# Performance work log

Hardware: AMD Instinct MI355X
Metric: run time of the kernel (lower is better)

## Reference

```python
"""Hybrid bidirectional encoder trunk: DEPTH layers, each = [adaLN-modulated RMSNorm -> parallel token mixers
(differential attention with ALiBi | bidirectional HGRN2 | bidirectional GLA) -> per-branch D_MODEL projections merged
by per-channel sigmoid gates -> output projection -> gated residual] then [adaLN-modulated RMSNorm -> squared-ReLU MLP
-> gated residual]; final RMSNorm.

Inputs:  x (BATCH, SEQ, D_MODEL) float32, c (BATCH, D_MODEL) float32 conditioning vector, plus stacked per-layer params.
Output:  (BATCH, SEQ, D_MODEL).
"""
import math
import jax, jax.numpy as jnp
from jax import lax
import numpy as np

D_MODEL = 1024
BATCH = 32
SEQ = 2048
DEPTH = 4

DA_HEADS = 4
DA_HEAD_DIM = 64
DA_V_DIM = 2 * DA_HEAD_DIM
DA_QK_WIDTH = DA_HEADS * 2 * DA_HEAD_DIM
DA_WIDTH = DA_HEADS * DA_V_DIM
Q_BLOCK = 128
HB_HEADS = 4
HB_HEAD_DIM = 64
HB_WIDTH = HB_HEADS * HB_HEAD_DIM
MAX_NEG_LOGIT = 80.0
GC_HEADS = 4
GC_KEY_DIM = 32
GC_VAL_DIM = 64
GC_KEY_WIDTH = GC_HEADS * GC_KEY_DIM
GC_WIDTH = GC_HEADS * GC_VAL_DIM
GC_GATE_RANK = 16
GC_GATE_NORMALIZER = 16.0
CHUNK = 64
N_BRANCH = 3
D_FF = 4 * D_MODEL
N_MOD = 6
EPS = 1e-6

IN_SIZES = (DA_QK_WIDTH, DA_QK_WIDTH, DA_WIDTH,
            HB_WIDTH, HB_WIDTH, HB_WIDTH, HB_WIDTH, HB_WIDTH,
            GC_KEY_WIDTH, GC_KEY_WIDTH, GC_WIDTH, GC_WIDTH,
            GC_GATE_RANK, GC_GATE_RANK,
            N_BRANCH * D_MODEL)
D_IN = (2 * DA_QK_WIDTH + DA_WIDTH + 5 * HB_WIDTH + 2 * GC_KEY_WIDTH + 2 * GC_WIDTH
        + 2 * GC_GATE_RANK + N_BRANCH * D_MODEL)


def rms_norm(x, g):
    xf = x.astype(jnp.float32)
    y = xf * lax.rsqrt(jnp.mean(xf * xf, axis=-1, keepdims=True) + EPS)
    return (y * g.astype(jnp.float32)).astype(x.dtype)


def split_cols(t, sizes):
    offs = np.cumsum(sizes)[:-1].tolist()
    return jnp.split(t, offs, axis=-1)


def to_heads(t, n_heads):
    b, s, w = t.shape
    return t.reshape(b, s, n_heads, w // n_heads).transpose(0, 2, 1, 3)


def from_heads(t):
    b, n, s, h = t.shape
    return t.transpose(0, 2, 1, 3).reshape(b, s, n * h)


def alibi_slopes(n):
    return jnp.array([2.0 ** (-8.0 * (i + 1) / n) for i in range(n)], dtype=jnp.float32)


def diff_attention(q, k, v, lam, slopes):
    """q, k: (B,H,2,S,d); v: (B,H,S,2d). Returns (softmax1 - lam*softmax2) @ v, (B,H,S,2d).
    Both maps carry the symmetric ALiBi penalty -m_h*|t-s|; queries are swept in Q_BLOCK blocks."""
    b, h, _, s, d = q.shape
    nb = s // Q_BLOCK
    scale = d ** -0.5
    q_blocks = jnp.moveaxis(q.reshape(b, h, 2, nb, Q_BLOCK, d), 3, 0)
    starts = jnp.arange(nb, dtype=jnp.int32) * Q_BLOCK
    key_pos = jnp.arange(s, dtype=jnp.int32)

    def one_block(args):
        qb, start = args
        scores = jnp.einsum('bhiqd,bhikd->bhiqk', qb, k).astype(jnp.float32) * scale
        q_pos = start + jnp.arange(Q_BLOCK, dtype=jnp.int32)
        dist = jnp.abs(q_pos[:, None] - key_pos[None, :]).astype(jnp.float32)
        scores = scores - slopes[:, None, None, None] * dist
        p = jax.nn.softmax(scores, axis=-1)
        w = p[:, :, 0] - lam * p[:, :, 1]
        return jnp.einsum('bhqk,bhkv->bhqv', w.astype(v.dtype), v)

    out = lax.map(one_block, (q_blocks, starts))
    return jnp.moveaxis(out, 0, 2).reshape(b, h, s, v.shape[-1])


def chunk_scan(q, k, v, log_a):
    """Gated linear recurrence S_t = diag(a_t) S_{t-1} + k_t v_t^T, o_t = S_t^T q_t, in chunkwise form.
    q, k, log_a: (B,H,S,dk); v: (B,H,S,dv). Returns (B,H,S,dv) float32."""
    b, h, s, dk = q.shape
    dv = v.shape[-1]
    nc = s // CHUNK

    def to_chunks(t):
        return jnp.moveaxis(t.astype(jnp.float32).reshape(b, h, nc, CHUNK, t.shape[-1]), 2, 0)

    causal_in_chunk = jnp.tril(jnp.ones((CHUNK, CHUNK), dtype=bool))[:, :, None]

    def step(state, inp):
        qc, kc, vc, ac = inp
        cum = jnp.cumsum(ac, axis=2)
        o_inter = jnp.einsum('bhtk,bhkv->bhtv', qc * jnp.exp(cum), state)
        diff = cum[:, :, :, None, :] - cum[:, :, None, :, :]
        decay = jnp.where(causal_in_chunk, jnp.exp(jnp.where(causal_in_chunk, diff, 0.0)), 0.0)
        scores = jnp.einsum('bhtk,bhsk,bhtsk->bhts', qc, kc, decay)
        o_intra = jnp.einsum('bhts,bhsv->bhtv', scores, vc)
        last = cum[:, :, -1:, :]
        new_state = jnp.exp(last[:, :, 0, :])[..., None] * state + jnp.einsum(
            'bhsk,bhsv->bhkv', kc * jnp.exp(last - cum), vc)
        return new_state, o_inter + o_intra

    state0 = jnp.zeros((b, h, dk, dv), jnp.float32)
    _, o = lax.scan(step, state0, (to_chunks(q), to_chunks(k), to_chunks(v), to_chunks(log_a)))
    return jnp.moveaxis(o, 0, 2).reshape(b, h, s, dv)


def bidir_scan(q, k_fwd, k_bwd, v, la_fwd, la_bwd):
    """Forward scan + backward scan (separate decays / keys per direction), summed."""
    flip = lambda t: jnp.flip(t, axis=2)
    fwd = chunk_scan(q, k_fwd, v, la_fwd)
    bwd = flip(chunk_scan(flip(q), flip(k_bwd), flip(v), flip(la_bwd)))
    return (fwd + bwd).astype(q.dtype)


def mixer_diff_attn(q_cols, k_cols, v_cols, lam_params, subln_g, layer_idx):
    b, s, _ = q_cols.shape

    def qk_heads(t):
        return t.reshape(b, s, DA_HEADS, 2, DA_HEAD_DIM).transpose(0, 2, 3, 1, 4)

    q = qk_heads(q_cols)
    k = qk_heads(k_cols)
    v = to_heads(v_cols, DA_HEADS)
    lam_init = 0.8 - 0.6 * math.exp(-0.3 * layer_idx)
    lp = lam_params.astype(jnp.float32)
    lam = jnp.exp(jnp.sum(lp[0] * lp[1])) - jnp.exp(jnp.sum(lp[2] * lp[3])) + lam_init
    o = diff_attention(q, k, v, lam, alibi_slopes(DA_HEADS))
    o = rms_norm(o, subln_g) * (1.0 - lam_init)
    return from_heads(o)


def mixer_hgrn2(q_cols, f_fwd_cols, f_bwd_cols, i_cols, g_cols, lower_bound, norm_g):
    """lower_bound: (2, HB_WIDTH) forget-gate lower bounds (fwd, bwd) for this layer."""
    q = jax.nn.silu(to_heads(q_cols, HB_HEADS)) * HB_HEAD_DIM ** -0.5
    v = to_heads(i_cols, HB_HEADS)

    def forget(cols, lb):
        z = to_heads(cols, HB_HEADS).astype(jnp.float32)
        lbh = lb.reshape(HB_HEADS, 1, HB_HEAD_DIM)
        log_f = jax.nn.log_sigmoid(z) + jnp.log1p(lbh * jnp.exp(jnp.minimum(-z, MAX_NEG_LOGIT)))
        k = (1.0 - lbh) * jax.nn.sigmoid(-z)
        return k, log_f

    k_f, la_f = forget(f_fwd_cols, lower_bound[0])
    k_b, la_b = forget(f_bwd_cols, lower_bound[1])
    o = rms_norm(bidir_scan(q, k_f, k_b, v, la_f, la_b), norm_g)
    return from_heads(o) * jax.nn.silu(g_cols)


def mixer_gla(q_cols, k_cols, v_cols, g_cols, lr_fwd, lr_bwd, gate_w2, gate_b, norm_g):
    q = to_heads(q_cols, GC_HEADS) * GC_KEY_DIM ** -0.5
    k = to_heads(k_cols, GC_HEADS)
    v = to_heads(v_cols, GC_HEADS)

    def log_decay(lr, w2, bias):
        z = (jnp.einsum('bsr,rk->bsk', lr, w2) + bias).astype(jnp.float32)
        return to_heads(jax.nn.log_sigmoid(z) / GC_GATE_NORMALIZER, GC_HEADS)

    la_f = log_decay(lr_fwd, gate_w2[0], gate_b[0])
    la_b = log_decay(lr_bwd, gate_w2[1], gate_b[1])
    o = rms_norm(bidir_scan(q, k, k, v, la_f, la_b), norm_g)
    return from_heads(o) * jax.nn.silu(g_cols)


def setup_inputs(seed: int = 0) -> dict:
    key = jax.random.key(seed)
    ks = jax.random.split(key, 21)
    nrm = lambda k, shape, scale: jax.random.normal(k, shape, jnp.float32) * scale
    gain = lambda k, shape: 1.0 + 0.05 * jax.random.normal(k, shape, jnp.float32)
    return {
        "x": nrm(ks[0], (BATCH, SEQ, D_MODEL), 1.0),
        "c": nrm(ks[1], (BATCH, D_MODEL), 1.0),
        "ada_w": nrm(ks[2], (DEPTH, D_MODEL, N_MOD * D_MODEL), 0.5 * D_MODEL ** -0.5),
        "ada_b": nrm(ks[3], (DEPTH, N_MOD * D_MODEL), 0.02),
        "norm_mix_g": gain(ks[4], (DEPTH, D_MODEL)),
        "norm_mlp_g": gain(ks[5], (DEPTH, D_MODEL)),
        "w_in": nrm(ks[6], (DEPTH, D_MODEL, D_IN), D_MODEL ** -0.5),
        "diff_lambda": nrm(ks[7], (DEPTH, 4, DA_HEAD_DIM), 0.1),
        "diff_subln_g": gain(ks[8], (DEPTH, DA_V_DIM)),
        "hgrn_lb_logits": nrm(ks[9], (DEPTH, 2, HB_WIDTH), 0.1),
        "hgrn_norm_g": gain(ks[10], (DEPTH, HB_HEAD_DIM)),
        "gla_gate_w2": nrm(ks[11], (DEPTH, 2, GC_GATE_RANK, GC_KEY_WIDTH), GC_GATE_RANK ** -0.5),
        "gla_gate_b": nrm(ks[12], (DEPTH, 2, GC_KEY_WIDTH), 0.1),
        "gla_norm_g": gain(ks[13], (DEPTH, GC_VAL_DIM)),
        "w_up_a": nrm(ks[14], (DEPTH, DA_WIDTH, D_MODEL), DA_WIDTH ** -0.5),
        "w_up_b": nrm(ks[15], (DEPTH, HB_WIDTH, D_MODEL), HB_WIDTH ** -0.5),
        "w_up_c": nrm(ks[16], (DEPTH, GC_WIDTH, D_MODEL), GC_WIDTH ** -0.5),
        "w_out": nrm(ks[17], (DEPTH, D_MODEL, D_MODEL), D_MODEL ** -0.5),
        "mlp_w1": nrm(ks[18], (DEPTH, D_MODEL, D_FF), D_MODEL ** -0.5),
        "mlp_w2": nrm(ks[19], (DEPTH, D_FF, D_MODEL), D_FF ** -0.5),
        "final_norm_g": gain(ks[20], (D_MODEL,)),
    }


def reference(x, c, ada_w, ada_b, norm_mix_g, norm_mlp_g, w_in, diff_lambda, diff_subln_g,
              hgrn_lb_logits, hgrn_norm_g, gla_gate_w2, gla_gate_b, gla_norm_g,
              w_up_a, w_up_b, w_up_c, w_out, mlp_w1, mlp_w2, final_norm_g):
    lb_w = jax.nn.softmax(hgrn_lb_logits.astype(jnp.float32), axis=0)
    lower_bounds = jnp.cumsum(lb_w, axis=0) - lb_w[0:1]
    cond = jax.nn.silu(c)
    for l in range(DEPTH):
        mod = cond @ ada_w[l] + ada_b[l]
        sh_m, sc_m, gt_m, sh_f, sc_f, gt_f = [t[:, None, :] for t in jnp.split(mod, N_MOD, axis=-1)]

        h = rms_norm(x, norm_mix_g[l]) * (1.0 + sc_m) + sh_m
        proj = jnp.einsum('bsd,de->bse', h, w_in[l])
        (a_q, a_k, a_v, b_q, b_ff, b_fb, b_i, b_g,
         c_q, c_k, c_v, c_g, c_lrf, c_lrb, gates) = split_cols(proj, IN_SIZES)
        o_a = mixer_diff_attn(a_q, a_k, a_v, diff_lambda[l], diff_subln_g[l], l)
        o_b = mixer_hgrn2(b_q, b_ff, b_fb, b_i, b_g, lower_bounds[l], hgrn_norm_g[l])
        o_c = mixer_gla(c_q, c_k, c_v, c_g, c_lrf, c_lrb, gla_gate_w2[l], gla_gate_b[l], gla_norm_g[l])
        g_a, g_b, g_c = jnp.split(jax.nn.sigmoid(gates), N_BRANCH, axis=-1)
        merged = g_a * (o_a @ w_up_a[l]) + g_b * (o_b @ w_up_b[l]) + g_c * (o_c @ w_up_c[l])
        x = x + gt_m * (merged @ w_out[l])

        h = rms_norm(x, norm_mlp_g[l]) * (1.0 + sc_f) + sh_f
        x = x + gt_f * (jnp.square(jax.nn.relu(h @ mlp_w1[l])) @ mlp_w2[l])
    return rms_norm(x, final_norm_g)
```

## Files before the change

### kernel.hip

```cpp
#include <hip/hip_runtime.h>
#include <hip/hip_cooperative_groups.h>
#include <cstdio>
#include <cstdint>
namespace cg = cooperative_groups;

#define LAS __attribute__((address_space(3)))
typedef unsigned short bf16_t;
typedef short bf16x8 __attribute__((ext_vector_type(8)));
typedef float f32x4 __attribute__((ext_vector_type(4)));
typedef float f32x2 __attribute__((ext_vector_type(2)));
typedef float f32x16 __attribute__((ext_vector_type(16)));
typedef unsigned u32x4 __attribute__((ext_vector_type(4)));
typedef short s16x4 __attribute__((ext_vector_type(4)));
typedef unsigned char uchar;

constexpr int D = 1024, SEQ = 2048, BATCH = 32, DEPTH = 4, DIN = 6688, LDP = 6912, DFF = 4096, NMOD = 6;
constexpr int GB = 16, TG = GB * SEQ, NGRP = BATCH / GB;
constexpr int CQ = 0, CK = 512, CV = 1024, BQ = 1536, BFF = 1792, BFB = 2048, BI = 2304, BG = 2560;
constexpr int GQ = 2816, GK = 2944, GV = 3072, GG = 3328, GLF = 3584, GLB = 3600, GATE = 3616;
constexpr float EPS = 1e-6f, LOG2E = 1.4426950408889634f;
constexpr float QSCALE = 0.125f * LOG2E;

constexpr size_t MiB = 1u << 20;
constexpr size_t WS_CTL = 0;
// ... 96 lines not shown
        const float* gp = gate + (size_t)((u.pm * BM) >> 11) * (NMOD * D) + col0;
#pragma unroll
        for (int bj = 0; bj < 2; ++bj) {
            const f32x4 g0 = *(const f32x4*)(gp + bj * HALF), g1 = *(const f32x4*)(gp + bj * HALF + 4);
#pragma unroll
            for (int ai = 0; ai < 2; ++ai) {
#pragma unroll
                for (int m = 0; m < 4; ++m) { const size_t off = (size_t)(row0 + ai * HALF + m * 16) * D + col0 + bj * HALF;
                    const f32x4 b0 = *(const f32x4*)(base + off), b1 = *(const f32x4*)(base + off + 4);
                    *(f32x4*)(out + off) = b0 + g0 * acc[ai][bj][m][0];
                    *(f32x4*)(out + off + 4) = b1 + g1 * acc[ai][bj][m][1];
                    if (m & 1) asm volatile("" ::: "memory"); }
            }
        }
    }
};
struct EpiMerge {
    const bf16_t* proj; bf16_t* O;
    __device__ __forceinline__ bool zero_after(const Unit& u) const { return u.seg == 2; }
    __device__ __forceinline__ void operator()(f32x4 (&acc)[2][2][4][2], const Unit& u, int wr, int wc, int fr, int fq) const {
        const int row0 = u.pm * BM + wr * 64 + fr, col0 = u.pn * BM + wc * 32 + 8 * fq;
        const int seg = u.seg;
#pragma unroll
        for (int ai = 0; ai < 2; ++ai)
#pragma unroll
            for (int m = 0; m < 4; ++m) { const size_t row = (size_t)(row0 + ai * HALF + m * 16); const bf16_t* gp = proj + row * LDP + GATE + col0;
#pragma unroll
                for (int bj = 0; bj < 2; ++bj) {
                    if (seg < 2) {
                        const u32x4 ga = *(const u32x4*)(gp + seg * D + bj * HALF), gb = *(const u32x4*)(gp + (seg + 1) * D + bj * HALF);
                        float r[8];
#pragma unroll
                        for (int j = 0; j < 4; ++j) {
                            const float a0 = fminf(fmaxf(bflo(ga[j]), -40.f), 40.f), a1 = fminf(fmaxf(bfhi(ga[j]), -40.f), 40.f);
                            const float b0 = fminf(fmaxf(bflo(gb[j]), -40.f), 40.f), b1 = fminf(fmaxf(bfhi(gb[j]), -40.f), 40.f);
                            r[2 * j] = (1.f + __expf(-b0)) * __builtin_amdgcn_rcpf(1.f + __expf(-a0));
                            r[2 * j + 1] = (1.f + __expf(-b1)) * __builtin_amdgcn_rcpf(1.f + __expf(-a1)); }
                        acc[ai][bj][m][0] = acc[ai][bj][m][0] * (f32x4){r[0], r[1], r[2], r[3]};
                        acc[ai][bj][m][1] = acc[ai][bj][m][1] * (f32x4){r[4], r[5], r[6], r[7]};
                    } else {
                        const u32x4 gc = *(const u32x4*)(gp + 2 * D + bj * HALF);
                        float r[8];
#pragma unroll
                        for (int j = 0; j < 4; ++j) {
                            const float c0 = fminf(fmaxf(bflo(gc[j]), -40.f), 40.f), c1 = fminf(fmaxf(bfhi(gc[j]), -40.f), 40.f);
                            r[2 * j] = __builtin_amdgcn_rcpf(1.f + __expf(-c0)); r[2 * j + 1] = __builtin_amdgcn_rcpf(1.f + __expf(-c1)); }
                        const f32x4 v0 = acc[ai][bj][m][0] * (f32x4){r[0], r[1], r[2], r[3]}, v1 = acc[ai][bj][m][1] * (f32x4){r[4], r[5], r[6], r[7]};
                        u32x4 w; w.x = cvt_pk_bf16(v0[0], v0[1]); w.y = cvt_pk_bf16(v0[2], v0[3]); w.z = cvt_pk_bf16(v1[0], v1[1]); w.w = cvt_pk_bf16(v1[2], v1[3]);
                        *(u32x4*)(O + row * D + col0 + bj * HALF) = w;
                    } } }
    }
};

template <class Epi, bool ALIGN_EPI = true>
__device__ __forceinline__ void gemm_phase(LAS uchar* lds, const Gemm g, const Order& S, const Epi& E) {
    const int tid = tid_fresh(), wid = __builtin_amdgcn_readfirstlane(tid >> 6), lane = tid & 63, wr = wid >> 2, wc = wid & 3, fr = lane & 15, fq = lane >> 4;
    const int K = g.K;
    unsigned voffA[2], voffB[2];
#pragma unroll
    for (int i = 0; i < 2; ++i) { int R, C; stage_rc(tid * 16 + i * 8192, R, C); const int Rb = (R & ~31) + perm32(R & 31);
        voffA[i] = (unsigned)(R * K + C) * 2u; voffB[i] = (unsigned)(Rb * K + C) * 2u; }
    const size_t kstep = (size_t)(BK * 2);
    const size_t hstep = (size_t)HALF * K * 2;
    const size_t tstep = 2 * hstep;
    const unsigned ldsw = (unsigned)wid * 1024u;
    const int aoff = lds_byte(wr * 64 + fr, fq * 8), boff = lds_byte(wc * 32 + fr, fq * 8);
#define PG8_SA(b, h) (((b) * 2 + (h)) * HTB)
#define PG8_SB(b, h) ((4 + (b) * 2 + (h)) * HTB)
#define PG8_STAGE(bufoff, gbase, voff) do { _Pragma("unroll") for (int _i = 0; _i < 2; ++_i) \
        __builtin_amdgcn_global_load_lds((const unsigned*)((const char*)(gbase) + (voff)[_i]), (LAS unsigned*)(lds + (bufoff) + ldsw + _i * 8192), 16, 0, 0); } while (0)
#define PG8_LDA(dst, b, h) do { _Pragma("unroll") for (int m = 0; m < 4; ++m) _Pragma("unroll") for (int k = 0; k < 2; ++k) dst[m][k] = *(const LAS bf16x8*)(lds + PG8_SA(b, h) + aoff + m * 2048 + k * 1024); } while (0)
#define PG8_LDB(dst, b, h) do { _Pragma("unroll") for (int n = 0; n < 2; ++n) _Pragma("unroll") for (int k = 0; k < 2; ++k) dst[n][k] = *(const LAS bf16x8*)(lds + PG8_SB(b, h) + boff + n * 2048 + k * 1024); } while (0)
#define PG8_MMA(ai, bj, At, Bt) do { __builtin_amdgcn_s_setprio(1); _Pragma("unroll") for (int m = 0; m < 4; ++m) _Pragma("unroll") for (int n = 0; n < 2; ++n) _Pragma("unroll") for (int k = 0; k < 2; ++k) \
        acc[ai][bj][m][n] = __builtin_amdgcn_mfma_f32_16x16x32_bf16(Bt[n][k], At[m][k], acc[ai][bj][m][n], 0, 0, 0); __builtin_amdgcn_s_setprio(0); } while (0)
#define PG8_WAIT_V(n) asm volatile("s_waitcnt vmcnt(" #n ")" ::: "memory")
#define PG8_WAIT_L(n) asm volatile("s_waitcnt lgkmcnt(" #n ")" ::: "memory")
#define PG8_BAR __builtin_amdgcn_s_barrier()
#define PG8_SCHED __builtin_amdgcn_sched_barrier(0)
    Unit cur, nxt; int ui = 0;
    if (!S.next(0, cur)) return;
    f32x4 acc[2][2][4][2];
#pragma unroll
    for (int a = 0; a < 2; ++a)
#pragma unroll
        for (int b = 0; b < 2; ++b)
#pragma unroll
            for (int m = 0; m < 4; ++m)
#pragma unroll
                for (int n = 0; n < 2; ++n) acc[a][b][m][n] = (f32x4){0.f, 0.f, 0.f, 0.f};
    bf16x8 At[4][2], B0[2][2], B1[2][2];
    const char* cA = (const char*)g.A + (size_t)cur.pm * tstep + (size_t)cur.koff * 2; const char* cB = (const char*)g.Bt + (size_t)cur.pn * tstep + (size_t)cur.koff * 2;
    PG8_STAGE(PG8_SB(0, 0), cB, voffB); PG8_STAGE(PG8_SB(0, 1), cB + hstep, voffB); PG8_STAGE(PG8_SA(0, 0), cA, voffA); PG8_STAGE(PG8_SA(0, 1), cA + hstep, voffA);
    if (wr == 1) PG8_BAR;
    PG8_WAIT_V(2); PG8_BAR;
    PG8_STAGE(PG8_SB(1, 0), cB + kstep, voffB); PG8_STAGE(PG8_SA(1, 0), cA + kstep, voffA); PG8_STAGE(PG8_SB(1, 1), cB + hstep + kstep, voffB);
    PG8_WAIT_V(6); PG8_BAR;
    for (;;) {
        const bool has_next = S.next(ui + 1, nxt);
        const char* nA = has_next ? (const char*)g.A + (size_t)nxt.pm * tstep + (size_t)nxt.koff * 2 : cA; const char* nB = has_next ? (const char*)g.Bt + (size_t)nxt.pn * tstep + (size_t)nxt.koff * 2 : cB;
        const int nt = cur.nt;
        for (int t = 0; t < nt; t += 2) {
            const bool last = (t == nt - 2);
            const char* a1 = cA + (size_t)(t + 1) * kstep;
            const char* a2 = last ? nA : cA + (size_t)(t + 2) * kstep; const char* b2 = last ? nB : cB + (size_t)(t + 2) * kstep;
            const char* a3 = a2 + kstep; const char* b3 = b2 + kstep;
            PG8_LDB(B0, 0, 0); PG8_LDB(B1, 0, 1); PG8_SCHED; PG8_LDA(At, 0, 0); PG8_STAGE(PG8_SA(1, 1), a1 + hstep, voffA);
            PG8_WAIT_V(8); PG8_WAIT_L(0); PG8_BAR; PG8_MMA(0, 0, At, B0); PG8_MMA(0, 1, At, B1); PG8_BAR; PG8_SCHED;
            PG8_LDA(At, 0, 1); PG8_STAGE(PG8_SB(0, 0), b2, voffB); PG8_STAGE(PG8_SB(0, 1), b2 + hstep, voffB); PG8_STAGE(PG8_SA(0, 0), a2, voffA);
            PG8_WAIT_V(8); PG8_WAIT_L(0); PG8_BAR; PG8_MMA(1, 0, At, B0); PG8_MMA(1, 1, At, B1); PG8_BAR; PG8_SCHED;
            PG8_LDB(B0, 1, 0); PG8_LDB(B1, 1, 1); PG8_SCHED; PG8_LDA(At, 1, 0); PG8_STAGE(PG8_SA(0, 1), a2 + hstep, voffA);
            PG8_WAIT_V(8); PG8_WAIT_L(0); PG8_BAR; PG8_MMA(0, 0, At, B0); PG8_MMA(0, 1, At, B1); PG8_BAR; PG8_SCHED;
            PG8_LDA(At, 1, 1); PG8_STAGE(PG8_SB(1, 0), b3, voffB); PG8_STAGE(PG8_SB(1, 1), b3 + hstep, voffB); PG8_STAGE(PG8_SA(1, 0), a3, voffA);
            PG8_WAIT_V(8); PG8_WAIT_L(0); PG8_BAR; PG8_MMA(1, 0, At, B0); PG8_MMA(1, 1, At, B1); PG8_BAR; PG8_SCHED;
        }
        if constexpr (ALIGN_EPI) { if (wr == 0) PG8_BAR; }
        E(acc, cur, wr, wc, fr, fq);
        if (!has_next) break;
        if (E.zero_after(cur)) {
#pragma unroll
            for (int a = 0; a < 2; ++a)
#pragma unroll
                for (int b = 0; b < 2; ++b)
#pragma unroll
                    for (int m = 0; m < 4; ++m)
#pragma unroll
                        for (int n = 0; n < 2; ++n) acc[a][b][m][n] = (f32x4){0.f, 0.f, 0.f, 0.f};
        }
        cur = nxt; cA = nA; cB = nB; ++ui;
        if constexpr (ALIGN_EPI) { if (wr == 1) PG8_BAR; }
    }
    PG8_WAIT_V(0);
    if constexpr (!ALIGN_EPI) { if (wr == 0) PG8_BAR; }
    PG8_BAR;
#undef PG8_SA
#undef PG8_SB
#undef PG8_STAGE
#undef PG8_LDA
#undef PG8_LDB
#undef PG8_MMA
#undef PG8_WAIT_V
#undef PG8_WAIT_L
#undef PG8_BAR
#undef PG8_SCHED
}
}

__device__ __forceinline__ int crow(int r, int hi) { return (r & 3) + 8 * (r >> 2) + 4 * hi; }
__device__ __forceinline__ s16x4 vtr(const LAS uchar* p) { return __builtin_bit_cast(s16x4, __builtin_amdgcn_ds_read_tr16_b64_v4i16((LAS s16x4*)p)); }
__device__ __forceinline__ float xhalf_max(float m) { auto rr = __builtin_amdgcn_permlane32_swap(__builtin_bit_cast(unsigned, m), __builtin_bit_cast(unsigned, m), false, false); return fmaxf(__builtin_bit_cast(float, rr[0]), __builtin_bit_cast(float, rr[1])); }
__device__ __forceinline__ float xhalf_sum(float m) { auto rr = __builtin_amdgcn_permlane32_swap(__builtin_bit_cast(unsigned, m), __builtin_bit_cast(unsigned, m), false, false); return __builtin_bit_cast(float, rr[0]) + __builtin_bit_cast(float, rr[1]); }

__device__ __forceinline__ void glds16(const void* gsrc, unsigned lds_dst) { unsigned keep;
    asm volatile("s_mov_b32 %0, m0\n\ts_mov_b32 m0, %2\n\ts_nop 0\n\tglobal_load_lds_dwordx4 %1, off\n\ts_mov_b32 m0, %0" : "=&s"(keep) : "v"(gsrc), "s"(lds_dst) : "memory"); }
constexpr int ATT_SLOT = 32768, ATT_WSF = 98304;
__device__ __forceinline__ void attn_unit(LAS uchar* lds, const bf16_t* proj, bf16_t* ocat, int bl, int h, int qb, float lam, float laminit, const float* sg) {
    const int tid = tid_fresh(), lane = tid & 63, r32 = lane & 31, hi = lane >> 5;
    const int wave = __builtin_amdgcn_readfirstlane(tid >> 6), mi = wave >> 2, rb = wave & 3;
    const size_t rowbase = (size_t)bl * SEQ;
    const int q0 = qb * 128 + rb * 32;
    const float m2 = exp2f(-2.f * (float)(h + 1)) * LOG2E;
    bf16x8 qf[4];
    const bf16_t* att = proj;
    const size_t hb = (size_t)(bl * 4 + h) * SEQ;
    { const bf16_t* qp = att + (hb + q0 + r32) * 384 + mi * 64 + hi * 8;
#pragma unroll
      for (int d0 = 0; d0 < 4; ++d0) qf[d0] = *(const bf16x8*)(qp + d0 * 16); }
    const int kkey = 4 * wave + (lane >> 4);
    const bf16_t* ksrc0 = att + (hb + kkey) * 384 + 128 + (((lane & 15) ^ (kkey & 15)) * 8);
    const bf16_t* ksrc1 = ksrc0 + (size_t)32 * 384;
    const bf16_t* vsrc0 = att + (hb + 16 * (wave & 3) + (lane >> 2)) * 384 + 256 + (wave >> 2) * 32 + (lane & 3) * 8;
    const bf16_t* vsrc1 = vsrc0 + 64;
    const unsigned lds0 = (unsigned)(uintptr_t)lds + (unsigned)wave * 1024u;
#define ATT_ISSUE(t, sb) do { const size_t go_ = (size_t)(t) * 64 * 384; const unsigned d_ = (unsigned)__builtin_amdgcn_readfirstlane((int)(lds0 + (unsigned)(sb))); \
        glds16(ksrc0 + go_, d_); glds16(ksrc1 + go_, d_ + 8192u); glds16(vsrc0 + go_, d_ + 16384u); glds16(vsrc1 + go_, d_ + 24576u); } while (0)
    LAS float* wsf = (LAS float*)(lds + ATT_WSF) + wave * 64;
    f32x16 o[4];
#pragma unroll
    for (int d = 0; d < 4; ++d)
#pragma unroll
        for (int r = 0; r < 16; ++r) o[d][r] = 0.f;
    float mhat = 0.f;
    f32x16 ol;
#pragma unroll
    for (int r = 0; r < 16; ++r) ol[r] = 0.f;
    const bf16x8 ones = (bf16x8){0x3F80, 0x3F80, 0x3F80, 0x3F80, 0x3F80, 0x3F80, 0x3F80, 0x3F80};
    int kfo[4];
#pragma unroll
    for (int d0 = 0; d0 < 4; ++d0) kfo[d0] = r32 * 256 + (((mi * 8 + 2 * d0 + hi) ^ (r32 & 15)) * 16);
    const int vfo = 16384 + ((lane >> 4) & 1) * 32 + (lane & 3) * 8 + (4 * hi + ((lane & 15) >> 2)) * 64;
    ATT_ISSUE(0, 0); ATT_ISSUE(1, ATT_SLOT);
    int slot_c = 0, slot_n = 2 * ATT_SLOT;
    for (int t = 0; t < SEQ / 64; ++t) {
        if (t + 1 < SEQ / 64) asm volatile("s_waitcnt vmcnt(4) lgkmcnt(0)" ::: "memory"); else asm volatile("s_waitcnt vmcnt(0) lgkmcnt(0)" ::: "memory");
        __builtin_amdgcn_s_barrier();
        asm volatile("" ::: "memory");
        if (t + 2 < SEQ / 64) ATT_ISSUE(t + 2, slot_n);
        const LAS uchar* sl = lds + slot_c;
        { const int nx = slot_c + ATT_SLOT; slot_n = slot_c; slot_c = (nx == 3 * ATT_SLOT) ? 0 : nx; }
        const float dq = (float)(q0 + r32 - 64 * t - 4 * hi);
        f32x16 p0, p1;
        const int side = (64 * t + 63 < q0) ? 1 : ((64 * t > q0 + 31) ? -1 : 0);
        if (side != 0) {
            const float sm = side > 0 ? m2 : -m2; const float base = __builtin_fmaf(-sm, dq, -mhat);
#pragma unroll
            for (int r = 0; r < 16; ++r) { const float kc = (float)((r & 3) + 8 * (r >> 2));
                p0[r] = __builtin_fmaf(sm, kc, base); p1[r] = __builtin_fmaf(sm, kc + 32.f, base); }
        } else {
#pragma unroll
            for (int r = 0; r < 16; ++r) { const float kc = (float)((r & 3) + 8 * (r >> 2));
                p0[r] = __builtin_fmaf(-m2, __builtin_fabsf(dq - kc), -mhat); p1[r] = __builtin_fmaf(-m2, __builtin_fabsf(dq - kc - 32.f), -mhat); }
        }
        __builtin_amdgcn_s_setprio(1);
#pragma unroll
        for (int d0 = 0; d0 < 4; ++d0) {
            const bf16x8 a0 = *(const LAS bf16x8*)(sl + kfo[d0]), a1 = *(const LAS bf16x8*)(sl + kfo[d0] + 8192);
            p0 = __builtin_amdgcn_mfma_f32_32x32x16_bf16(a0, qf[d0], p0, 0, 0, 0);
            p1 = __builtin_amdgcn_mfma_f32_32x32x16_bf16(a1, qf[d0], p1, 0, 0, 0); }
        __builtin_amdgcn_s_setprio(0);
        float rm = fmaxf(p0[0], p1[0]);
#pragma unroll
        for (int r = 1; r < 16; ++r) rm = fmaxf(rm, fmaxf(p0[r], p1[r]));
        rm = xhalf_max(rm);
        const bool first = (t == 0);
        if (first || __any(rm > 8.f)) {
            const float dl = first ? rm : fmaxf(rm, 0.f);
            mhat += dl;
#pragma unroll
            for (int r = 0; r < 16; ++r) { p0[r] -= dl; p1[r] -= dl; }
            if (!first) {
                const float f = __builtin_amdgcn_exp2f(-dl);
                if (hi == 0) wsf[r32] = f;
                float fr_[16];
#pragma unroll
                for (int r = 0; r < 16; ++r) fr_[r] = wsf[crow(r, hi)];
#pragma unroll
                for (int d = 0; d < 4; ++d)
#pragma unroll
                    for (int r = 0; r < 16; ++r) o[d][r] *= fr_[r];
#pragma unroll
                for (int r = 0; r < 16; ++r) ol[r] *= fr_[r];
            }
        }
#pragma unroll
        for (int r = 0; r < 16; ++r) { p0[r] = __builtin_amdgcn_exp2f(p0[r]); p1[r] = __builtin_amdgcn_exp2f(p1[r]); }
        u32x4 pw[4];
#pragma unroll
        for (int j = 0; j < 4; ++j) { pw[0][j] = cvt_pk_bf16(p0[2 * j], p0[2 * j + 1]); pw[1][j] = cvt_pk_bf16(p0[8 + 2 * j], p0[8 + 2 * j + 1]);
                                      pw[2][j] = cvt_pk_bf16(p1[2 * j], p1[2 * j + 1]); pw[3][j] = cvt_pk_bf16(p1[8 + 2 * j], p1[8 + 2 * j + 1]); }
        __builtin_amdgcn_s_setprio(1);
#pragma unroll
        for (int d = 0; d < 4; ++d)
#pragma unroll
            for (int ks = 0; ks < 4; ++ks) {
                const s16x4 lo = vtr(sl + vfo + d * 4096 + ks * 1024), hh = vtr(sl + vfo + d * 4096 + ks * 1024 + 512);
                const bf16x8 vf = (bf16x8){lo[0], lo[1], lo[2], lo[3], hh[0], hh[1], hh[2], hh[3]};
                o[d] = __builtin_amdgcn_mfma_f32_32x32x16_bf16(__builtin_bit_cast(bf16x8, pw[ks]), vf, o[d], 0, 0, 0); }
#pragma unroll
        for (int ks = 0; ks < 4; ++ks) ol = __builtin_amdgcn_mfma_f32_32x32x16_bf16(__builtin_bit_cast(bf16x8, pw[ks]), ones, ol, 0, 0, 0);
        __builtin_amdgcn_s_setprio(0);
    }
#undef ATT_ISSUE
    float fr_[16];
#pragma unroll
    for (int r = 0; r < 16; ++r) fr_[r] = (mi == 0 ? 1.f : lam) / ol[r];
    __syncthreads();
    LAS float* X = (LAS float*)lds + rb * 4096;
    if (mi == 1) {
#pragma unroll
        for (int d = 0; d < 4; ++d)
#pragma unroll
            for (int r = 0; r < 16; ++r) X[(d * 16 + r) * 64 + lane] = o[d][r] * fr_[r];
    }
    __syncthreads();
    if (mi == 0) {
        float ss[16];
#pragma unroll
        for (int r = 0; r < 16; ++r) ss[r] = 0.f;
#pragma unroll
        for (int d = 0; d < 4; ++d)
#pragma unroll
            for (int r = 0; r < 16; ++r) { const float v = o[d][r] * fr_[r] - X[(d * 16 + r) * 64 + lane]; o[d][r] = v; ss[r] += v * v; }
#pragma unroll
        for (int r = 0; r < 16; ++r) {
#pragma unroll
            for (int s = 1; s < 32; s <<= 1) ss[r] += __shfl_xor(ss[r], s);
            ss[r] = rsqrtf(ss[r] * (1.f / 128.f) + EPS) * (1.f - laminit); }
        float gv[4];
#pragma unroll
        for (int d = 0; d < 4; ++d) gv[d] = sg[d * 32 + r32];
#pragma unroll
        for (int r = 0; r < 16; ++r) { bf16_t* op = ocat + (rowbase + q0 + crow(r, hi)) * D + h * 128 + r32;
#pragma unroll
            for (int d = 0; d < 4; ++d) op[d * 32] = (bf16_t)f2bf(o[d][r] * ss[r] * gv[d]); }
    }
    __syncthreads();
}

template <int DK, bool HG>
__device__ __forceinline__ void scan_item(LAS uchar* lds, const bf16_t* proj, float* oraw0, float* oraw1, bf16_t* ocat, unsigned* done, int bl, int h, int dir, const float* lb  ,
                                          const float* normg  , const float* w2  , const float* gbias  ) {
    constexpr int KPW = DK / 8, TB = 32, NS = TB / 16, NR = TB / 8, GS = 4;
    LAS float* sA = (LAS float*)lds;
    LAS float* sK = sA + TB * DK;
    LAS float* sQ = sK + TB * DK;
    LAS float* sV = sQ + TB * DK;
    LAS float* sP = sV + TB * 64;
    const int tid = tid_fresh(), lane = tid & 63, wave = __builtin_amdgcn_readfirstlane(tid >> 6);
    const int ps = tid >> 5, pi = tid & 31;
    const size_t rowbase = (size_t)bl * SEQ;
    float* oraw = dir == 0 ? oraw0 : oraw1;
    __syncthreads();
    {
        float lb0 = 0.f, lb1 = 0.f, w2c[16], bias = 0.f;
        if (HG) { lb0 = lb[dir * 256 + h * 64 + pi]; lb1 = lb[dir * 256 + h * 64 + pi + 32]; }
        else {
#pragma unroll
            for (int r = 0; r < 16; ++r) w2c[r] = w2[(dir * 16 + r) * 128 + h * 32 + pi];
            bias = gbias[dir * 128 + h * 32 + pi]; }
        f32x2 S[KPW / 2];
#pragma unroll
        for (int j = 0; j < KPW / 2; ++j) S[j] = (f32x2){0.f, 0.f};
        bf16_t rz0[2][NS], rz1[2][NS], rq0[2][NS], rq1[2][NS], rv0[2][NS], rv1[2][NS], rk0[2][NS]; u32x4 rl0[2][NS], rl1[2][NS];
#pragma unroll
        for (int i = 0; i < NS; ++i) for (int e = 0; e < 2; ++e) { rz0[e][i] = rz1[e][i] = rq0[e][i] = rq1[e][i] = rv0[e][i] = rv1[e][i] = rk0[e][i] = 0; rl0[e][i] = rl1[e][i] = (u32x4){0, 0, 0, 0}; }
#define SCAN_LOAD(blk, E_) do { _Pragma("unroll") for (int i_ = 0; i_ < NS; ++i_) { const int st_ = (blk) * TB + ps + 16 * i_; const int tok_ = dir == 0 ? st_ : 2047 - st_; const bf16_t* pr_ = proj + (rowbase + tok_) * LDP; \
        if (HG) { const int zc_ = (dir == 0 ? BFF : BFB) + h * 64 + pi; rz0[E_][i_] = pr_[zc_]; rz1[E_][i_] = pr_[zc_ + 32]; rq0[E_][i_] = pr_[BQ + h * 64 + pi]; rq1[E_][i_] = pr_[BQ + h * 64 + pi + 32]; rv0[E_][i_] = pr_[BI + h * 64 + pi]; rv1[E_][i_] = pr_[BI + h * 64 + pi + 32]; } \
        else { const u32x4* lp_ = (const u32x4*)(pr_ + (dir == 0 ? GLF : GLB)); rl0[E_][i_] = lp_[0]; rl1[E_][i_] = lp_[1]; rk0[E_][i_] = pr_[GK + h * 32 + pi]; rq0[E_][i_] = pr_[GQ + h * 32 + pi]; rv0[E_][i_] = pr_[GV + h * 64 + pi]; rv1[E_][i_] = pr_[GV + h * 64 + pi + 32]; } } } while (0)
        SCAN_LOAD(0, 0); SCAN_LOAD(1, 1);
        for (int blk2 = 0; blk2 < SEQ / TB; blk2 += 2) {
            { const int blk = blk2;
#pragma unroll
            for (int i = 0; i < NS; ++i) {
                const int st = ps + 16 * i;
                if (HG) {
                    const float z0 = bf2f(rz0[0][i]), z1 = bf2f(rz1[0][i]);
                    const float s0 = __builtin_amdgcn_rcpf(1.f + __expf(-z0)), s1 = __builtin_amdgcn_rcpf(1.f + __expf(-z1));
                    sA[st * 64 + pi] = s0 * (1.f + lb0 * __expf(fminf(-z0, 80.f))); sA[st * 64 + pi + 32] = s1 * (1.f + lb1 * __expf(fminf(-z1, 80.f)));
                    sK[st * 64 + pi] = (1.f - lb0) * __builtin_amdgcn_rcpf(1.f + __expf(z0)); sK[st * 64 + pi + 32] = (1.f - lb1) * __builtin_amdgcn_rcpf(1.f + __expf(z1));
                    const float q0 = bf2f(rq0[0][i]), q1 = bf2f(rq1[0][i]);
                    sQ[st * 64 + pi] = q0 * __builtin_amdgcn_rcpf(1.f + __expf(-q0)) * 0.125f; sQ[st * 64 + pi + 32] = q1 * __builtin_amdgcn_rcpf(1.f + __expf(-q1)) * 0.125f;
                } else {
                    float z = bias;
#pragma unroll
                    for (int j = 0; j < 4; ++j) { z += bflo(rl0[0][i][j]) * w2c[2 * j] + bfhi(rl0[0][i][j]) * w2c[2 * j + 1]; z += bflo(rl1[0][i][j]) * w2c[8 + 2 * j] + bfhi(rl1[0][i][j]) * w2c[8 + 2 * j + 1]; }
                    const float ls = fminf(z, 0.f) - __logf(1.f + __expf(-fabsf(z)));
                    sA[st * 32 + pi] = __expf(ls * (1.f / 16.f));
                    sK[st * 32 + pi] = bf2f(rk0[0][i]);
                    sQ[st * 32 + pi] = bf2f(rq0[0][i]) * 0.17677669529663687f;
                }
                sV[st * 64 + pi] = bf2f(rv0[0][i]); sV[st * 64 + pi + 32] = bf2f(rv1[0][i]);
            }
            asm volatile("s_waitcnt lgkmcnt(0)" ::: "memory"); __builtin_amdgcn_s_barrier(); asm volatile("" ::: "memory");
            if (blk + 2 < SEQ / TB) SCAN_LOAD(blk + 2, 0);
            for (int s0_ = 0; s0_ < TB; s0_ += GS) {
                float vv[GS]; f32x4 a4[GS][KPW / 4], k4[GS][KPW / 4], q4[GS][KPW / 4];
#pragma unroll
                for (int g = 0; g < GS; ++g) { const int s = s0_ + g; vv[g] = sV[s * 64 + lane];
#pragma unroll
                    for (int j4 = 0; j4 < KPW / 4; ++j4) { a4[g][j4] = *(const LAS f32x4*)(sA + s * DK + wave * KPW + j4 * 4); k4[g][j4] = *(const LAS f32x4*)(sK + s * DK + wave * KPW + j4 * 4); q4[g][j4] = *(const LAS f32x4*)(sQ + s * DK + wave * KPW + j4 * 4); } }
                float po[GS];
#pragma unroll
                for (int g = 0; g < GS; ++g) {
                    f32x2 op = (f32x2){0.f, 0.f};
#pragma unroll
                    for (int j4 = 0; j4 < KPW / 4; ++j4) {
                        const f32x2 kv0 = (f32x2){k4[g][j4][0], k4[g][j4][1]} * vv[g], kv1 = (f32x2){k4[g][j4][2], k4[g][j4][3]} * vv[g];
                        S[2 * j4] = __builtin_elementwise_fma((f32x2){a4[g][j4][0], a4[g][j4][1]}, S[2 * j4], kv0);
                        S[2 * j4 + 1] = __builtin_elementwise_fma((f32x2){a4[g][j4][2], a4[g][j4][3]}, S[2 * j4 + 1], kv1);
                        op = __builtin_elementwise_fma((f32x2){q4[g][j4][0], q4[g][j4][1]}, S[2 * j4], op);
                        op = __builtin_elementwise_fma((f32x2){q4[g][j4][2], q4[g][j4][3]}, S[2 * j4 + 1], op); }
                    po[g] = op[0] + op[1]; }
#pragma unroll
                for (int g = 0; g < GS; ++g) sP[((s0_ + g) * 8 + wave) * 64 + lane] = po[g];
            }
            asm volatile("s_waitcnt lgkmcnt(0)" ::: "memory"); __builtin_amdgcn_s_barrier(); asm volatile("" ::: "memory");
#pragma unroll
            for (int j2 = 0; j2 < NR; ++j2) {
                const int s = wave + 8 * j2; const int tok = dir == 0 ? blk * TB + s : 2047 - (blk * TB + s);
                float sum = 0.f;
#pragma unroll
                for (int w = 0; w < 8; ++w) sum += sP[(s * 8 + w) * 64 + lane];
                oraw[(rowbase + tok) * 512 + (HG ? 0 : 256) + h * 64 + lane] = sum;
            }
            }
            { const int blk = blk2 + 1;
#pragma unroll
            for (int i = 0; i < NS; ++i) {
                const int st = ps + 16 * i;
                if (HG) {
                    const float z0 = bf2f(rz0[1][i]), z1 = bf2f(rz1[1][i]);
                    const float s0 = __builtin_amdgcn_rcpf(1.f + __expf(-z0)), s1 = __builtin_amdgcn_rcpf(1.f + __expf(-z1));
                    sA[st * 64 + pi] = s0 * (1.f + lb0 * __expf(fminf(-z0, 80.f))); sA[st * 64 + pi + 32] = s1 * (1.f + lb1 * __expf(fminf(-z1, 80.f)));
                    sK[st * 64 + pi] = (1.f - lb0) * __builtin_amdgcn_rcpf(1.f + __expf(z0)); sK[st * 64 + pi + 32] = (1.f - lb1) * __builtin_amdgcn_rcpf(1.f + __expf(z1));
                    const float q0 = bf2f(rq0[1][i]), q1 = bf2f(rq1[1][i]);
                    sQ[st * 64 + pi] = q0 * __builtin_amdgcn_rcpf(1.f + __expf(-q0)) * 0.125f; sQ[st * 64 + pi + 32] = q1 * __builtin_amdgcn_rcpf(1.f + __expf(-q1)) * 0.125f;
                } else {
                    float z = bias;
#pragma unroll
                    for (int j = 0; j < 4; ++j) { z += bflo(rl0[1][i][j]) * w2c[2 * j] + bfhi(rl0[1][i][j]) * w2c[2 * j + 1]; z += bflo(rl1[1][i][j]) * w2c[8 + 2 * j] + bfhi(rl1[1][i][j]) * w2c[8 + 2 * j + 1]; }
                    const float ls = fminf(z, 0.f) - __logf(1.f + __expf(-fabsf(z)));
                    sA[st * 32 + pi] = __expf(ls * (1.f / 16.f));
                    sK[st * 32 + pi] = bf2f(rk0[1][i]);
                    sQ[st * 32 + pi] = bf2f(rq0[1][i]) * 0.17677669529663687f;
                }
                sV[st * 64 + pi] = bf2f(rv0[1][i]); sV[st * 64 + pi + 32] = bf2f(rv1[1][i]);
            }
            asm volatile("s_waitcnt lgkmcnt(0)" ::: "memory"); __builtin_amdgcn_s_barrier(); asm volatile("" ::: "memory");
            if (blk + 2 < SEQ / TB) SCAN_LOAD(blk + 2, 1);
            for (int s0_ = 0; s0_ < TB; s0_ += GS) {
                float vv[GS]; f32x4 a4[GS][KPW / 4], k4[GS][KPW / 4], q4[GS][KPW / 4];
#pragma unroll
                for (int g = 0; g < GS; ++g) { const int s = s0_ + g; vv[g] = sV[s * 64 + lane];
#pragma unroll
// ... 395 lines not shown
```

Measured before the change: 15.92 ms.

## Skew PV matmul by one tile for second wave group in attention loop

The attention key/value ring buffer grows from three to four LDS slots. Waves computing the second softmax map (mi==1) now defer their P·V MFMAs by one iteration. Each such wave applies the previous tile's probabilities before computing the current tile's scores, with an extra drain iteration at the end. The skew is meant to desynchronise the two wave groups, so one group's exp/softmax work overlaps the other's matrix work. The cost is a larger LDS footprint, which may lower occupancy, plus probabilities kept live across iterations, which adds register pressure.

```diff
diff --git a/kernel.hip b/kernel.hip
--- a/kernel.hip
+++ b/kernel.hip
@@ -272,7 +272,7 @@
 
 __device__ __forceinline__ void glds16(const void* gsrc, unsigned lds_dst) { unsigned keep;
     asm volatile("s_mov_b32 %0, m0\n\ts_mov_b32 m0, %2\n\ts_nop 0\n\tglobal_load_lds_dwordx4 %1, off\n\ts_mov_b32 m0, %0" : "=&s"(keep) : "v"(gsrc), "s"(lds_dst) : "memory"); }
-constexpr int ATT_SLOT = 32768, ATT_WSF = 98304;
+constexpr int ATT_SLOT = 32768, ATT_WSF = 131072;
 __device__ __forceinline__ void attn_unit(LAS uchar* lds, const bf16_t* proj, bf16_t* ocat, int bl, int h, int qb, float lam, float laminit, const float* sg) {
     const int tid = tid_fresh(), lane = tid & 63, r32 = lane & 31, hi = lane >> 5;
     const int wave = __builtin_amdgcn_readfirstlane(tid >> 6), mi = wave >> 2, rb = wave & 3;
@@ -309,14 +309,26 @@
     for (int d0 = 0; d0 < 4; ++d0) kfo[d0] = r32 * 256 + (((mi * 8 + 2 * d0 + hi) ^ (r32 & 15)) * 16);
     const int vfo = 16384 + ((lane >> 4) & 1) * 32 + (lane & 3) * 8 + (4 * hi + ((lane & 15) >> 2)) * 64;
     ATT_ISSUE(0, 0); ATT_ISSUE(1, ATT_SLOT);
-    int slot_c = 0, slot_n = 2 * ATT_SLOT;
-    for (int t = 0; t < SEQ / 64; ++t) {
-        if (t + 1 < SEQ / 64) asm volatile("s_waitcnt vmcnt(4) lgkmcnt(0)" ::: "memory"); else asm volatile("s_waitcnt vmcnt(0) lgkmcnt(0)" ::: "memory");
-        __builtin_amdgcn_s_barrier();
-        asm volatile("" ::: "memory");
-        if (t + 2 < SEQ / 64) ATT_ISSUE(t + 2, slot_n);
-        const LAS uchar* sl = lds + slot_c;
-        { const int nx = slot_c + ATT_SLOT; slot_n = slot_c; slot_c = (nx == 3 * ATT_SLOT) ? 0 : nx; }
+    u32x4 pw[4];
+#pragma unroll
+    for (int k = 0; k < 4; ++k) pw[k] = (u32x4){0u, 0u, 0u, 0u};
+#define ATT_PV(SLP) do { const LAS uchar* sv_ = (SLP); __builtin_amdgcn_s_setprio(1); \
+        _Pragma("unroll") for (int d = 0; d < 4; ++d) _Pragma("unroll") for (int ks = 0; ks < 4; ++ks) { \
+            const s16x4 lo = vtr(sv_ + vfo + d * 4096 + ks * 1024), hh = vtr(sv_ + vfo + d * 4096 + ks * 1024 + 512); \
+            const bf16x8 vf = (bf16x8){lo[0], lo[1], lo[2], lo[3], hh[0], hh[1], hh[2], hh[3]}; \
+            o[d] = __builtin_amdgcn_mfma_f32_32x32x16_bf16(__builtin_bit_cast(bf16x8, pw[ks]), vf, o[d], 0, 0, 0); } \
+        _Pragma("unroll") for (int ks = 0; ks < 4; ++ks) ol = __builtin_amdgcn_mfma_f32_32x32x16_bf16(__builtin_bit_cast(bf16x8, pw[ks]), ones, ol, 0, 0, 0); \
+        __builtin_amdgcn_s_setprio(0); } while (0)
+    for (int t = 0; t <= SEQ / 64; ++t) {
+        if (t < SEQ / 64) {
+            if (t + 1 < SEQ / 64) asm volatile("s_waitcnt vmcnt(4) lgkmcnt(0)" ::: "memory"); else asm volatile("s_waitcnt vmcnt(0) lgkmcnt(0)" ::: "memory");
+            __builtin_amdgcn_s_barrier();
+            asm volatile("" ::: "memory");
+            if (t + 2 < SEQ / 64) ATT_ISSUE(t + 2, ((t + 2) & 3) * ATT_SLOT);
+        }
+        if (mi == 1 && t > 0) ATT_PV(lds + ((t - 1) & 3) * ATT_SLOT);
+        if (t < SEQ / 64) {
+            const LAS uchar* sl = lds + (t & 3) * ATT_SLOT;
         const float dq = (float)(q0 + r32 - 64 * t - 4 * hi);
         f32x16 p0, p1;
         const int side = (64 * t + 63 < q0) ? 1 : ((64 * t > q0 + 31) ? -1 : 0);
@@ -363,22 +375,13 @@
         }
 #pragma unroll
         for (int r = 0; r < 16; ++r) { p0[r] = __builtin_amdgcn_exp2f(p0[r]); p1[r] = __builtin_amdgcn_exp2f(p1[r]); }
-        u32x4 pw[4];
 #pragma unroll
         for (int j = 0; j < 4; ++j) { pw[0][j] = cvt_pk_bf16(p0[2 * j], p0[2 * j + 1]); pw[1][j] = cvt_pk_bf16(p0[8 + 2 * j], p0[8 + 2 * j + 1]);
                                       pw[2][j] = cvt_pk_bf16(p1[2 * j], p1[2 * j + 1]); pw[3][j] = cvt_pk_bf16(p1[8 + 2 * j], p1[8 + 2 * j + 1]); }
-        __builtin_amdgcn_s_setprio(1);
-#pragma unroll
-        for (int d = 0; d < 4; ++d)
-#pragma unroll
-            for (int ks = 0; ks < 4; ++ks) {
-                const s16x4 lo = vtr(sl + vfo + d * 4096 + ks * 1024), hh = vtr(sl + vfo + d * 4096 + ks * 1024 + 512);
-                const bf16x8 vf = (bf16x8){lo[0], lo[1], lo[2], lo[3], hh[0], hh[1], hh[2], hh[3]};
-                o[d] = __builtin_amdgcn_mfma_f32_32x32x16_bf16(__builtin_bit_cast(bf16x8, pw[ks]), vf, o[d], 0, 0, 0); }
-#pragma unroll
-        for (int ks = 0; ks < 4; ++ks) ol = __builtin_amdgcn_mfma_f32_32x32x16_bf16(__builtin_bit_cast(bf16x8, pw[ks]), ones, ol, 0, 0, 0);
-        __builtin_amdgcn_s_setprio(0);
-    }
+            if (mi == 0) ATT_PV(sl);
+        }
+    }
+#undef ATT_PV
 #undef ATT_ISSUE
     float fr_[16];
 #pragma unroll
```

Result: no change. 15.86 ms (-0.4%).
